# Kernel tuning notes

Measured on AMD Instinct MI355X. Metric: run time of the kernel, lower is better.

Reference implementation:

```python
"""One inference step of a 1-layer hybrid streaming encoder (Griffin-style parallel branches).

Layer (per layer l < DEPTH):
  xn = RMSNorm(x)
  [x_rnn | x_pool | gate_logits] = xn @ w_in        (one combined input projection)
  branch A: causal depthwise conv (width 4) -> RG-LRU (block-diagonal gates, per-token scan)
  branch B: multi-scale causal trailing-mean pooling (windows 2,4,8,16 on 4 channel groups),
            minus the token, per-group linear map, per-channel scale
  merged = sigmoid(g_A) * (A @ w_br_lru) + sigmoid(g_B) * (B @ w_br_pool)
  x = x + merged @ w_out
  x = x + ConvFFN(RMSNorm(x))    (up-projection -> causal depthwise conv width 3 -> GeGLU -> down)
final RMSNorm.

Inputs:
  x_prompt (BATCH, SEQ, D_MODEL)           first SEQ frames of new streams (positions 0..SEQ-1)
  x_sample (DEC_BATCH, DEC_SEQ, D_MODEL)   next frames of running streams (positions PAST_LEN..)
  state_lru_h    (DEPTH, DEC_BATCH, D_RNN)                 RG-LRU hidden state
  state_lru_conv (DEPTH, DEC_BATCH, LRU_CONV-1, D_RNN)     last 3 RG-LRU conv input rows
  state_pool     (DEPTH, DEC_BATCH, POOL_HIST, D_POOL)     last 15 pooling input rows
  state_ffn_conv (DEPTH, DEC_BATCH, FFN_CONV-1, 2*D_FF)    last 2 up-projected FFN rows
  followed by the weights (leading DEPTH axis per layer, norm_final shared).
Output tuple:
  (y_prompt (BATCH, SEQ, D_MODEL), y_sample (DEC_BATCH, DEC_SEQ, D_MODEL),
   new_lru_h_prompt (DEPTH, BATCH, D_RNN), new_lru_conv_prompt (DEPTH, BATCH, 3, D_RNN),
   new_pool_prompt (DEPTH, BATCH, 15, D_POOL), new_ffn_conv_prompt (DEPTH, BATCH, 2, 2*D_FF),
   new_lru_h_sample (DEPTH, DEC_BATCH, D_RNN), new_lru_conv_sample (DEPTH, DEC_BATCH, 3, D_RNN),
   new_pool_sample (DEPTH, DEC_BATCH, 15, D_POOL), new_ffn_conv_sample (DEPTH, DEC_BATCH, 2, 2*D_FF))
"""
import jax, jax.numpy as jnp
from jax import lax

D_MODEL = 1024
BATCH = 8
SEQ = 4096
DEPTH = 1
DEC_BATCH = 16
DEC_SEQ = 16
PAST_LEN = 2048

D_RNN = D_MODEL
N_LRU_BLOCKS = 16
LRU_BLOCK = D_RNN // N_LRU_BLOCKS
LRU_CONV = 4
LRU_C = 8.0
D_POOL = D_MODEL
POOL_WINDOWS = (2, 4, 8, 16)
N_POOL_GROUPS = len(POOL_WINDOWS)
POOL_GROUP = D_POOL // N_POOL_GROUPS
POOL_HIST = max(POOL_WINDOWS) - 1
N_BRANCH = 2
D_IN = D_RNN + D_POOL + N_BRANCH * D_MODEL
D_FF = 3 * D_MODEL
FFN_CONV = 3
EPS = 1e-6


def rmsnorm(x, g):
    xf = x.astype(jnp.float32)
    y = xf * lax.rsqrt(jnp.mean(xf * xf, axis=-1, keepdims=True) + EPS)
    return (y * g.astype(jnp.float32)).astype(x.dtype)


def causal_dwconv(x, prev, w, b):
    width = w.shape[0]
    t_len = x.shape[1]
    buf = jnp.concatenate([prev.astype(x.dtype), x], axis=1)
    y = buf[:, 0:t_len] * w[0]
    for k in range(1, width):
        y = y + buf[:, k:k + t_len] * w[k]
    return y + b, buf[:, -(width - 1):]


def rg_lru(u, h0, w_a, b_a, w_x, b_x, lam):
    bsz, t_len, _ = u.shape
    ub = u.reshape(bsz, t_len, N_LRU_BLOCKS, LRU_BLOCK)
    r = jax.nn.sigmoid(jnp.einsum('btnc,ncd->btnd', ub, w_a).reshape(bsz, t_len, D_RNN) + b_a)
    i = jax.nn.sigmoid(jnp.einsum('btnc,ncd->btnd', ub, w_x).reshape(bsz, t_len, D_RNN) + b_x)
    log_a = (-LRU_C * r.astype(jnp.float32)) * jax.nn.softplus(-lam.astype(jnp.float32))
    a = jnp.exp(log_a)
    mult = jnp.sqrt(-jnp.expm1(2.0 * log_a))
    b = mult * (i * u).astype(jnp.float32)
    b = b.at[:, 0].add(a[:, 0] * h0.astype(jnp.float32))

    def combine(left, right):
        a1, b1 = left
        a2, b2 = right
        return a1 * a2, a2 * b1 + b2

    _, h = lax.associative_scan(combine, (a, b), axis=1)
    return h.astype(u.dtype), h[:, -1]


def multiscale_pool(p, prev, offset, w_pool, scale):
    bsz, t_len, _ = p.shape
    buf = jnp.concatenate([prev.astype(p.dtype), p], axis=1)
    buf_f = buf.astype(jnp.float32)
    cs = jnp.concatenate([jnp.zeros((bsz, 1, D_POOL), jnp.float32), jnp.cumsum(buf_f, axis=1)], axis=1)
    end = cs[:, POOL_HIST + 1:]
    pos = offset + jnp.arange(t_len)
    outs = []
    for g, w in enumerate(POOL_WINDOWS):
        sl = slice(g * POOL_GROUP, (g + 1) * POOL_GROUP)
        start = POOL_HIST + 1 - w
        s = end[..., sl] - cs[:, start:start + t_len, sl]
        cnt = jnp.minimum(pos + 1, w).astype(jnp.float32)[None, :, None]
        outs.append(s / cnt)
    pooled = (jnp.concatenate(outs, axis=-1) - p.astype(jnp.float32)).astype(p.dtype)
    pooled = pooled.reshape(bsz, t_len, N_POOL_GROUPS, POOL_GROUP)
    y = jnp.einsum('btgc,gcd->btgd', pooled, w_pool).reshape(bsz, t_len, D_POOL) * scale
    return y, buf[:, -POOL_HIST:]


def conv_ffn(xn, prev, w_up, w_conv, b_conv, w_down):
    h = xn @ w_up
    h, new_buf = causal_dwconv(h, prev, w_conv, b_conv)
    g, v = h[..., :D_FF], h[..., D_FF:]
    return (jax.nn.gelu(g) * v) @ w_down, new_buf


def trunk_layer(x, h0, lru_buf, pool_buf, ffn_buf, offset,
                norm_mix, w_in, conv_lru_w, conv_lru_b, w_ra, b_ra, w_ix, b_ix, lru_lambda,
                w_pool, pool_scale, w_br_lru, w_br_pool, w_out,
                norm_ffn, w_up, conv_ffn_w, conv_ffn_b, w_down):
    bsz, t_len, _ = x.shape
    xn = rmsnorm(x, norm_mix)
    z = xn @ w_in
    x_rnn = z[..., :D_RNN]
    x_pool = z[..., D_RNN:D_RNN + D_POOL]
    gate_logits = z[..., D_RNN + D_POOL:].reshape(bsz, t_len, N_BRANCH, D_MODEL)
    u, new_lru_buf = causal_dwconv(x_rnn, lru_buf, conv_lru_w, conv_lru_b)
    h, h_last = rg_lru(u, h0, w_ra, b_ra, w_ix, b_ix, lru_lambda)
    pp, new_pool_buf = multiscale_pool(x_pool, pool_buf, offset, w_pool, pool_scale)
    gates = jax.nn.sigmoid(gate_logits)
    merged = gates[:, :, 0] * (h @ w_br_lru) + gates[:, :, 1] * (pp @ w_br_pool)
    x = x + merged @ w_out
    f, new_ffn_buf = conv_ffn(rmsnorm(x, norm_ffn), ffn_buf, w_up, conv_ffn_w, conv_ffn_b, w_down)
    x = x + f
    return x, h_last, new_lru_buf, new_pool_buf, new_ffn_buf


def run_stack(x, st_h, st_lru, st_pool, st_ffn, offset, layer_w, norm_final):
    hs, lrus, pools, ffns = [], [], [], []
    for l in range(DEPTH):
        x, h_last, lb, pb, fb = trunk_layer(x, st_h[l], st_lru[l], st_pool[l], st_ffn[l], offset,
                                           *[w[l] for w in layer_w])
        hs.append(h_last)
        lrus.append(lb)
        pools.append(pb)
        ffns.append(fb)
    return (rmsnorm(x, norm_final), jnp.stack(hs), jnp.stack(lrus), jnp.stack(pools), jnp.stack(ffns))


def setup_inputs(seed: int = 0) -> dict:
    key = jax.random.key(seed)
    ks = jax.random.split(key, 32)

    def nrm(k, shape, scale):
        return jax.random.normal(k, shape, jnp.float32) * scale

    u_lam = jax.random.uniform(ks[12], (DEPTH, D_RNN), jnp.float32, 0.9, 0.999)
    return {
        'x_prompt': nrm(ks[0], (BATCH, SEQ, D_MODEL), 1.0),
        'x_sample': nrm(ks[1], (DEC_BATCH, DEC_SEQ, D_MODEL), 1.0),
        'state_lru_h': nrm(ks[2], (DEPTH, DEC_BATCH, D_RNN), 0.5),
        'state_lru_conv': nrm(ks[3], (DEPTH, DEC_BATCH, LRU_CONV - 1, D_RNN), 1.0),
        'state_pool': nrm(ks[4], (DEPTH, DEC_BATCH, POOL_HIST, D_POOL), 1.0),
        'state_ffn_conv': nrm(ks[5], (DEPTH, DEC_BATCH, FFN_CONV - 1, 2 * D_FF), 1.0),
        'norm_mix': 1.0 + nrm(ks[6], (DEPTH, D_MODEL), 0.02),
        'w_in': nrm(ks[7], (DEPTH, D_MODEL, D_IN), D_MODEL ** -0.5),
        'conv_lru_w': nrm(ks[8], (DEPTH, LRU_CONV, D_RNN), 0.5),
        'conv_lru_b': nrm(ks[9], (DEPTH, D_RNN), 0.02),
        'w_ra': nrm(ks[10], (DEPTH, N_LRU_BLOCKS, LRU_BLOCK, LRU_BLOCK), LRU_BLOCK ** -0.5),
        'b_ra': nrm(ks[11], (DEPTH, D_RNN), 0.02),
        'w_ix': nrm(ks[13], (DEPTH, N_LRU_BLOCKS, LRU_BLOCK, LRU_BLOCK), LRU_BLOCK ** -0.5),
        'b_ix': nrm(ks[14], (DEPTH, D_RNN), 0.02),
        'lru_lambda': jnp.log(u_lam) - jnp.log1p(-u_lam),
        'w_pool': nrm(ks[15], (DEPTH, N_POOL_GROUPS, POOL_GROUP, POOL_GROUP), POOL_GROUP ** -0.5),
        'pool_scale': 1.0 + nrm(ks[16], (DEPTH, D_POOL), 0.02),
        'w_br_lru': nrm(ks[17], (DEPTH, D_RNN, D_MODEL), D_RNN ** -0.5),
        'w_br_pool': nrm(ks[18], (DEPTH, D_POOL, D_MODEL), D_POOL ** -0.5),
        'w_out': nrm(ks[19], (DEPTH, D_MODEL, D_MODEL), D_MODEL ** -0.5),
        'norm_ffn': 1.0 + nrm(ks[20], (DEPTH, D_MODEL), 0.02),
        'w_up': nrm(ks[21], (DEPTH, D_MODEL, 2 * D_FF), D_MODEL ** -0.5),
        'conv_ffn_w': nrm(ks[22], (DEPTH, FFN_CONV, 2 * D_FF), 0.5),
        'conv_ffn_b': nrm(ks[23], (DEPTH, 2 * D_FF), 0.02),
        'w_down': nrm(ks[24], (DEPTH, D_FF, D_MODEL), D_FF ** -0.5),
        'norm_final': 1.0 + nrm(ks[25], (D_MODEL,), 0.02),
    }


def reference(x_prompt, x_sample, state_lru_h, state_lru_conv, state_pool, state_ffn_conv,
              norm_mix, w_in, conv_lru_w, conv_lru_b, w_ra, b_ra, w_ix, b_ix, lru_lambda,
              w_pool, pool_scale, w_br_lru, w_br_pool, w_out,
              norm_ffn, w_up, conv_ffn_w, conv_ffn_b, w_down, norm_final):
    layer_w = (norm_mix, w_in, conv_lru_w, conv_lru_b, w_ra, b_ra, w_ix, b_ix, lru_lambda,
               w_pool, pool_scale, w_br_lru, w_br_pool, w_out,
               norm_ffn, w_up, conv_ffn_w, conv_ffn_b, w_down)
    dt = x_prompt.dtype
    p_h0 = jnp.zeros((DEPTH, BATCH, D_RNN), jnp.float32)
    p_lru0 = jnp.zeros((DEPTH, BATCH, LRU_CONV - 1, D_RNN), dt)
    p_pool0 = jnp.zeros((DEPTH, BATCH, POOL_HIST, D_POOL), dt)
    p_ffn0 = jnp.zeros((DEPTH, BATCH, FFN_CONV - 1, 2 * D_FF), dt)
    y_prompt, p_h, p_lru, p_pool, p_ffn = run_stack(x_prompt, p_h0, p_lru0, p_pool0, p_ffn0, 0,
                                                    layer_w, norm_final)
    y_sample, s_h, s_lru, s_pool, s_ffn = run_stack(x_sample, state_lru_h, state_lru_conv, state_pool,
                                                    state_ffn_conv, PAST_LEN, layer_w, norm_final)
    return (y_prompt, y_sample, p_h, p_lru, p_pool, p_ffn, s_h, s_lru, s_pool, s_ffn)
```

## Files before the change

kernel.hip:

```cpp
#include <hip/hip_runtime.h>
#include <cstdio>
#include <cstdint>
#define MK_ONE_LAUNCH 1
namespace pg8 {
#define PG8_LAS __attribute__((address_space(3)))
typedef unsigned short bf16_t;
typedef short bf16x8 __attribute__((ext_vector_type(8)));
typedef float f32x4 __attribute__((ext_vector_type(4)));
typedef unsigned u32x4 __attribute__((ext_vector_type(4)));
typedef unsigned u32x2 __attribute__((ext_vector_type(2)));
constexpr int BM = 256, BK = 64, HALF = 128, HTB = HALF * BK * 2  , STAGE_BYTES = 8 * HTB, NXCD = 8, WGM = 8;

__host__ __device__ __forceinline__ int lds_byte(int r, int c) { const int st = (r >> 4) * 2 + (c >> 5), rr = r & 15, cc = c & 31, ob = rr * 64 + cc * 2; return st * 1024 + (ob ^ (((ob >> 9) & 1) << 5)); }
__host__ __device__ __forceinline__ void stage_rc(int b, int& R, int& C) { const int st = b / 1024, sb = b % 1024, swz = sb ^ (((sb >> 9) & 1) << 5); R = (st >> 1) * 16 + swz / 64; C = (st & 1) * 32 + (swz % 64) / 2; }
__host__ __device__ __forceinline__ int perm32(int rho) { const int n = rho >> 4, i = rho & 15; return 8 * (i >> 2) + 4 * n + (i & 3); }
__host__ __device__ __forceinline__ int amap_row(int R) { return 128 * (R >> 6) + 8 * (R & 15) + ((R >> 4) & 3); }

struct Unit { int pm, pn; };
struct Gemm { const bf16_t* A; const bf16_t* Bt; int K, lda, ldb; };

struct StaticOrder {
    int nM, nN, nwg, G, c;
    __host__ __device__ void init(int M, int N, int G_, int c_) { nM = M / BM; nN = N / BM; nwg = nM * nN; G = G_; c = c_; }
    __host__ __device__ bool next(int i, Unit& u) const {
// ... 503 lines not shown
#pragma unroll
                for (int bj = 0; bj < 2; ++bj) { const int oc = bj * DFF + gcol + 4 * n;
                    const f32x4 w0 = *(const f32x4*)(cw + oc), w1 = *(const f32x4*)(cw + DUP + oc), w2 = *(const f32x4*)(cw + 2 * DUP + oc), bb = *(const f32x4*)(cb + oc);
                    const f32x4 h = acc[0][bj][m][n] * rs; f32x4 hm1, hm2;
#pragma unroll
                    for (int e = 0; e < 4; ++e) { hm1[e] = __shfl_up(h[e], 1, 16); hm2[e] = __shfl_up(h[e], 2, 16); }
                    if (fr_ < 2) { const f32x4 s1 = *(const f32x4*)(stf + (size_t)(seq * 2 + 1) * DUP + oc); if (fr_ == 0) { hm1 = s1; hm2 = *(const f32x4*)(stf + (size_t)(seq * 2 + 0) * DUP + oc); } else hm2 = s1; }
                    if (fr_ >= 14) *(f32x4*)(ofs + (size_t)(seq * 2 + (fr_ - 14)) * DUP + oc) = h;
                    const f32x4 c = bb + w0 * hm2 + w1 * hm1 + w2 * h;
                    if (bj == 0) gc = c;
                    else { f32x4 a;
#pragma unroll
                        for (int e = 0; e < 4; ++e) a[e] = gelu_tanh(gc[e]) * c[e];
                        pk[2 * n] = pg8::cvt_pk_bf16(a[0], a[1]); pk[2 * n + 1] = pg8::cvt_pk_bf16(a[2], a[3]); } } }
            v4u w; w.x = pk[0]; w.y = pk[1]; w.z = pk[2]; w.w = pk[3];
            *(v4u*)(ACT + row * DFF + gcol) = w;
        }
    }
};
struct EpiUp {
    static constexpr bool PERM = true, AMAP = true, MID = false;
    bf16* ACT; const float* cw; const float* cb; const float* stf; float* ofp; float* ofs; LAS unsigned char* lx; int pm0; bf16* scr; float* HA; float* HB;
    template <int NA, int NB> __device__ __forceinline__ void run(f32x4 (&acc)[NA][NB][4][2], const Unit& u, int, int, int wr, int wc, int fr, int fq) const {
        int pm_ = u.pm, pn_ = u.pn, fr_ = fr, fq_ = fq; asm volatile("" : "+s"(pm_), "+s"(pn_), "+v"(fr_), "+v"(fq_));
        const bool samp = (pm_ == STILE); const int j = pm_ - pm0;
        const LAS float* RS = (const LAS float*)(lx + RS_OFF) + j * 256 + 128 * wr + 8 * fr_;
        const f32x4 rsa = *(const LAS f32x4*)RS, rsb = *(const LAS f32x4*)(RS + 4);
        const float rs[8] = {rsa[0], rsa[1], rsa[2], rsa[3], rsb[0], rsb[1], rsb[2], rsb[3]};
        const int cbase = 32 * wc + 8 * fq_, gcol = 128 * pn_ + cbase;
        const LAS float* Ein = (const LAS float*)(lx + (wr == 0 ? (j == 0 ? EDGE_START_OFF : EDGE_PREV_OFF + 2048 * (j & 1)) : EDGE_MID_OFF));
        LAS float* Eout = (LAS float*)(lx + (wr == 0 ? EDGE_MID_OFF : EDGE_PREV_OFF + 2048 * ((j + 1) & 1)));
        const int seq = samp ? (8 * wr + (fr_ >> 1)) : (pm_ >> 4);
        const bool lastp = (!samp) && !scr && ((pm_ & 15) == 15) && wr == 1 && fr_ == 15;
        if (!samp && fr_ == 15) {
#pragma unroll
            for (int n = 0; n < 2; ++n)
#pragma unroll
                for (int bj = 0; bj < 2; ++bj) { const int cc = bj * 128 + cbase + 4 * n;
                    *(LAS f32x4*)(Eout + cc) = acc[1][bj][2][n] * rs[6]; *(LAS f32x4*)(Eout + 256 + cc) = acc[1][bj][3][n] * rs[7]; } }
        asm volatile("s_waitcnt lgkmcnt(0)" ::: "memory"); __builtin_amdgcn_s_barrier(); asm volatile("" ::: "memory");
        const size_t astr = scr ? 128 : DFF;
        bf16* ap = scr ? scr + (size_t)(128 * wr + 8 * fr_) * 128 + cbase : ACT + (size_t)(pm_ * 256 + 128 * wr + 8 * fr_) * DFF + gcol;
#pragma unroll
        for (int n = 0; n < 2; ++n) {
            f32x4 gc[8];
#pragma unroll
            for (int bj = 0; bj < 2; ++bj) {
                const int cc = bj * 128 + cbase + 4 * n, oc = bj * DFF + gcol + 4 * n;
                const LAS float* cwl = (const LAS float*)(lx + CWL_OFF) + cc;
                const f32x4 w0 = *(const LAS f32x4*)cwl, w1 = *(const LAS f32x4*)(cwl + 256), w2 = *(const LAS f32x4*)(cwl + 512), bb = *(const LAS f32x4*)(cwl + 768);
                const f32x4 h6 = acc[1][bj][2][n] * rs[6], h7 = acc[1][bj][3][n] * rs[7];
                f32x4 hm1, hm2;
#pragma unroll
                for (int e = 0; e < 4; ++e) { hm1[e] = dpp_shr1(h7[e]); hm2[e] = dpp_shr1(h6[e]); }
                if (!samp) {
                    if (fr_ == 0) { hm2 = *(const LAS f32x4*)(Ein + cc); hm1 = *(const LAS f32x4*)(Ein + 256 + cc); }
                    if (lastp) { *(f32x4*)(ofp + (size_t)(seq * 2 + 0) * DUP + oc) = h6; *(f32x4*)(ofp + (size_t)(seq * 2 + 1) * DUP + oc) = h7; }
                    if (j == 3 && wr == 1 && fr_ == 15 && !scr) { float* ha = HA + ((size_t)((pm0 >> 2) + 1) * 24 + pn_) * 512 + cc; *(f32x4*)ha = h6; *(f32x4*)(ha + 256) = h7; }
                    if (j == 0 && wr == 0 && fr_ == 0 && !scr) { float* hb = HB + ((size_t)(pm0 >> 2) * 24 + pn_) * 512 + cc; *(f32x4*)hb = acc[0][bj][0][n] * rs[0]; *(f32x4*)(hb + 256) = acc[0][bj][1][n] * rs[1]; }
                } else {
                    if (!(fr_ & 1)) { hm2 = *(const f32x4*)(stf + (size_t)(seq * 2 + 0) * DUP + oc); hm1 = *(const f32x4*)(stf + (size_t)(seq * 2 + 1) * DUP + oc); }
                    else { *(f32x4*)(ofs + (size_t)(seq * 2 + 0) * DUP + oc) = h6; *(f32x4*)(ofs + (size_t)(seq * 2 + 1) * DUP + oc) = h7; }
                }
                f32x4 p2 = hm2, p1 = hm1;
#pragma unroll
                for (int q = 0; q < 8; ++q) {
                    const f32x4 hq = (q == 6) ? h6 : (q == 7) ? h7 : acc[q >> 2][bj][q & 3][n] * rs[q];
                    const f32x4 c = bb + w0 * p2 + w1 * p1 + w2 * hq;
                    p2 = p1; p1 = hq;
                    if (bj == 0) gc[q] = c;
                    else { f32x4 a;
#pragma unroll
                        for (int e = 0; e < 4; ++e) a[e] = gelu_tanh(gc[q][e]) * c[e];
                        v2u w; w.x = pg8::cvt_pk_bf16(a[0], a[1]); w.y = pg8::cvt_pk_bf16(a[2], a[3]);
                        *(v2u*)(ap + (size_t)q * astr + 4 * n) = w; }
                }
            }
        }
        LDS_WAIT();
    }
};
template <class RowMap>
__device__ __forceinline__ void p0_transpose_item(const float* W, int ldw, int k0, int n0, bf16* WT, size_t ldt, int kcol0, RowMap drow, const float* kscale, LAS float* scr, int lane) {
#pragma unroll 8
    for (int i = 0; i < 32; ++i) { const int kk = 2 * i + (lane >> 5); float v = W[(size_t)(k0 + kk) * ldw + n0 + (lane & 31)]; if (kscale) v *= kscale[k0 + kk]; scr[kk * 33 + (lane & 31)] = v; }
    LDS_WAIT(); asm volatile("" ::: "memory");
    const int c = lane & 7;
#pragma unroll
    for (int j = 0; j < 4; ++j) { const int n = (lane >> 3) + 8 * j; const LAS float* s = scr + (8 * c) * 33 + n;
        v4u o; o.x = pk2(s[0 * 33], s[1 * 33]); o.y = pk2(s[2 * 33], s[3 * 33]); o.z = pk2(s[4 * 33], s[5 * 33]); o.w = pk2(s[6 * 33], s[7 * 33]);
        *(v4u*)(WT + (size_t)drow(n0 + n) * ldt + kcol0 + k0 + 8 * c) = o; }
    LDS_WAIT(); asm volatile("" ::: "memory");
}
struct RowId { __device__ __forceinline__ int operator()(int n) const { return n; } };
struct RowUp { __device__ __forceinline__ int operator()(int n) const { const int half = n >= DFF ? 1 : 0, c = n - half * DFF; return (c >> 7) * 256 + half * 128 + (c & 127); } };

__device__ __forceinline__ void p0_prologue(const KP& p, LAS unsigned char* lds, int vcu, int G, int wave, int lane) {
    LAS float* scr = (LAS float*)(lds + wave * 16384);
    const int gw = vcu * NWAVES + wave, NGW = G * NWAVES;
    unsigned char* ws = p.ws;
    bf16* Win_t = (bf16*)(ws + WS_WIN); bf16* Wg_t = (bf16*)(ws + WS_WG); bf16* Wbp_t = (bf16*)(ws + WS_WBP); bf16* Wpool_b = (bf16*)(ws + WS_WPOOL);
    constexpr int I_IN = (DM / 64) * (DIN / 32), I_SQ = (DM / 64) * (DM / 32), I_G = 32 * 2, I_PC = 4 * 256 * 256 / 512;
    constexpr int NITEMS = I_IN + I_SQ + I_G + I_PC;
    for (int it = gw; it < NITEMS; it += NGW) {
        int r = it;
        if (r < I_IN) { const int nblk = DIN / 32; p0_transpose_item(p.in[I_WIN], DIN, 64 * (r / nblk), 32 * (r % nblk), Win_t, DM, 0, RowId(), nullptr, scr, lane); continue; } r -= I_IN;
        if (r < I_SQ) { const int nblk = DM / 32; p0_transpose_item(p.in[I_WBRP], DM, 64 * (r / nblk), 32 * (r % nblk), Wbp_t, DM, 0, RowId(), p.in[I_PSCALE], scr, lane); continue; } r -= I_SQ;
        if (r < I_G) { const int mat = r >> 1, nb = r & 1; const float* W = (mat < 16 ? p.in[I_WRA] : p.in[I_WIX]) + (size_t)(mat & 15) * 4096;
          p0_transpose_item(W, 64, 0, 32 * nb, Wg_t + (size_t)mat * 4096, 64, 0, RowId(), nullptr, scr, lane); continue; } r -= I_G;
        { const float* s = p.in[I_WPOOL] + (size_t)r * 512 + lane * 8; const f32x4 a = *(const f32x4*)s, b = *(const f32x4*)(s + 4);
          v4u o; o.x = pk2(a[0], a[1]); o.y = pk2(a[2], a[3]); o.z = pk2(b[0], b[1]); o.w = pk2(b[2], b[3]); *(v4u*)(Wpool_b + (size_t)r * 512 + lane * 8) = o; }
    }
    {
        bf16* XN = (bf16*)(ws + WS_R0); const float* g1 = p.in[I_NMIX];
        f32x4 gv[4];
#pragma unroll
        for (int j = 0; j < 4; ++j) gv[j] = *((const f32x4*)g1 + lane + 64 * j);
        for (int m0 = gw; m0 < M; m0 += 2 * NGW) {
            f32x4 v[2][4]; float s[2];
#pragma unroll
            for (int r = 0; r < 2; ++r) { const int m = m0 + r * NGW; s[r] = 0.f;
                if (m < M) { const float* xrow = m < MP ? p.in[I_XP] + (size_t)m * DM : p.in[I_XS] + (size_t)(m - MP) * DM; const f32x4* xr = (const f32x4*)xrow + lane;
#pragma unroll
                    for (int j = 0; j < 4; ++j) v[r][j] = xr[64 * j]; } }
#pragma unroll
            for (int r = 0; r < 2; ++r) { const int m = m0 + r * NGW;
                if (m < M) {
#pragma unroll
                    for (int j = 0; j < 4; ++j) s[r] += (v[r][j][0] * v[r][j][0] + v[r][j][1] * v[r][j][1]) + (v[r][j][2] * v[r][j][2] + v[r][j][3] * v[r][j][3]);
                    const float rstd = 1.0f / sqrtf(wave_sum(s[r]) * (1.f / DM) + EPS);
                    v2u* o8 = (v2u*)(XN + (size_t)m * DM) + lane;
#pragma unroll
                    for (int j = 0; j < 4; ++j) { const f32x4 y = v[r][j] * rstd * gv[j]; v2u o; o.x = pk2(y[0], y[1]); o.y = pk2(y[2], y[3]); o8[64 * j] = o; } } }
        }
    }
}
__device__ __forceinline__ void p1_weights(const KP& p, LAS unsigned char* lds, int gw, int NGW, int wave, int lane) {
    LAS float* scr = (LAS float*)(lds + wave * 16384);
    unsigned char* ws = p.ws;
    bf16* Wcat_t = (bf16*)(ws + WS_WCAT); bf16* Wout_t = (bf16*)(ws + WS_WOUT); bf16* Wup_t = (bf16*)(ws + WS_WUP); bf16* Wdn_t = (bf16*)(ws + WS_WDN);
    constexpr int I_UP = (DM / 64) * (DUP / 32), I_SQ = (DM / 64) * (DM / 32), I_DN = (DFF / 64) * (DM / 32);
    for (int it = gw; it < I_UP + 2 * I_SQ + I_DN; it += NGW) {
        int r = it;
        if (r < I_SQ) { const int nblk = DM / 32; p0_transpose_item(p.in[I_WBRL], DM, 64 * (r / nblk), 32 * (r % nblk), Wcat_t, 2048, 0, RowId(), nullptr, scr, lane); continue; } r -= I_SQ;
        if (r < I_SQ) { const int nblk = DM / 32; p0_transpose_item(p.in[I_WOUT], DM, 64 * (r / nblk), 32 * (r % nblk), Wout_t, DM, 0, RowId(), nullptr, scr, lane); continue; } r -= I_SQ;
        if (r < I_UP) { const int nblk = DUP / 32; p0_transpose_item(p.in[I_WUP], DUP, 64 * (r / nblk), 32 * (r % nblk), Wup_t, DM, 0, RowUp(), p.in[I_NFFN]  , scr, lane); continue; } r -= I_UP;
        { const int nblk = DM / 32; p0_transpose_item(p.in[I_WDN], DM, 64 * (r / nblk), 32 * (r % nblk), Wdn_t, DFF, 0, RowId(), nullptr, scr, lane); }
    }
}

constexpr int XR_OFF = 0, XR_BYTES = 16 * 19 * 128, SEG_OFF = 40960, CIN_OFF = 45056;
template <bool FINAL>
__device__ __forceinline__ void lru_unit(const KP& p, LAS unsigned char* lds, int pm, int n, int tid, int lane, int wave) {
    constexpr bool samp = true;
    const bf16* ZR = (const bf16*)(p.ws + WS_R1); const bf16* Wg_t = (const bf16*)(p.ws + WS_WG);
    typedef float f32x2v __attribute__((ext_vector_type(2)));
    f32x2v* SUMM = (f32x2v*)(p.ws + WS_SUMM);
    bf16* HP = (bf16*)(p.ws + WS_R3);
    LAS unsigned char* XR = lds + XR_OFF; LAS f32x2v* SEG = (LAS f32x2v*)(lds + SEG_OFF); LAS float* CIN = (LAS float*)(lds + CIN_OFF);
    const int t0 = samp ? 0 : 256 * (pm & 15);
    __syncthreads();
    for (int idx = tid; idx < 304 * 8; idx += NWAVES * 64) {
        const int row = idx >> 3, ck = idx & 7, g = row / 19, k = row - g * 19, tt = 16 * g + k - 3;
        v4u v = {0u, 0u, 0u, 0u};
        if (!samp) { if (t0 + tt >= 0) v = *(const v4u*)(ZR + (size_t)(pm * 256 + tt) * 2048 + n * 64 + ck * 8); }
        else if (k < 3) { const float* s = p.in[I_STLC] + (size_t)(g * 3 + k) * DM + n * 64 + ck * 8; const f32x4 a = *(const f32x4*)s, b = *(const f32x4*)(s + 4);
            v.x = pk2(a[0], a[1]); v.y = pk2(a[2], a[3]); v.z = pk2(b[0], b[1]); v.w = pk2(b[2], b[3]); }
        else v = *(const v4u*)(ZR + (size_t)(MP + 16 * g + k - 3) * 2048 + n * 64 + ck * 8);
        *(LAS v4u*)(XR + row * 128 + ck * 16) = v;
    }
    if (FINAL && !samp && tid < 64) {
        const int npre = pm & 15; f32x2v sv[15];
#pragma unroll
        for (int k = 0; k < 15; ++k) sv[k] = (k < npre) ? SUMM[(size_t)(pm - npre + k) * DM + n * 64 + tid] : (f32x2v){1.f, 0.f};
        float c = 0.f;
#pragma unroll
        for (int k = 0; k < 15; ++k) c = sv[k].y + sv[k].x * c;
        CIN[tid] = c;
    }
    __syncthreads();
    const int i16 = lane & 15, fq = lane >> 4;
    const float* cwl = p.in[I_CLW]; const float* cbl = p.in[I_CLB];
    bf16x8 fa[2][2];
#pragma unroll
    for (int ks = 0; ks < 2; ++ks) {
        const int ch0 = 32 * ks + 8 * fq; f32x4 w[4][2], bb[2];
#pragma unroll
        for (int tp = 0; tp < 4; ++tp) { w[tp][0] = *(const f32x4*)(cwl + tp * DM + n * 64 + ch0); w[tp][1] = *(const f32x4*)(cwl + tp * DM + n * 64 + ch0 + 4); }
        bb[0] = *(const f32x4*)(cbl + n * 64 + ch0); bb[1] = *(const f32x4*)(cbl + n * 64 + ch0 + 4);
#pragma unroll
        for (int m = 0; m < 2; ++m) {
            const int tau = 8 * (i16 >> 2) + 4 * m + (i16 & 3), T = 32 * wave + tau, rb = (T >> 4) * 19 + (T & 15);
            f32x4 u0 = bb[0], u1 = bb[1];
#pragma unroll
            for (int tp = 0; tp < 4; ++tp) { const v4u x = *(const LAS v4u*)(XR + (rb + tp) * 128 + ch0 * 2);
                u0 += w[tp][0] * (f32x4){bflo(x.x), bfhi(x.x), bflo(x.y), bfhi(x.y)}; u1 += w[tp][1] * (f32x4){bflo(x.z), bfhi(x.z), bflo(x.w), bfhi(x.w)}; }
            v4u f; f.x = pk2(u0[0], u0[1]); f.y = pk2(u0[2], u0[3]); f.z = pk2(u1[0], u1[1]); f.w = pk2(u1[2], u1[3]);
            fa[m][ks] = __builtin_bit_cast(bf16x8, f);
        }
    }
    float hloc[4][8], pc[4][8], P8[4], H8[4];
    const int T0 = 32 * wave + 8 * fq, rb0 = (T0 >> 4) * 19 + (T0 & 15);
#pragma unroll
    for (int nb = 0; nb < 4; ++nb) {
        const int ch = 16 * nb + i16, gch = n * 64 + ch;
        f32x4 aR[2] = {{0.f, 0.f, 0.f, 0.f}, {0.f, 0.f, 0.f, 0.f}}, aI[2] = {{0.f, 0.f, 0.f, 0.f}, {0.f, 0.f, 0.f, 0.f}};
#pragma unroll
        for (int ks = 0; ks < 2; ++ks) {
            const bf16x8 bR = *(const bf16x8*)(Wg_t + (size_t)(n * 64 + ch) * 64 + 8 * fq + 32 * ks);
// ... 124 lines not shown
            for (int q = 0; q < 8; ++q) {
                const float u = cbv[b2] + c0[b2] * x[q] + c1[b2] * x[q + 1] + c2[b2] * x[q + 2] + c3[b2] * x[q + 3];
                const float r = sigmoidf_fast(aR[q >> 2][q & 3] + bra[b2]), ig = sigmoidf_fast(aI[q >> 2][q & 3] + bix[b2]);
                const float a = __builtin_amdgcn_exp2f(r * c8[b2]);
                const float b = __builtin_amdgcn_sqrtf(fmaxf(__builtin_fmaf(-a, a, 1.0f), 0.f)) * ig * u;
                hl = __builtin_fmaf(a, hl, b); P = P * a; hloc[b2][q] = hl; pc[b2][q] = P; }
            P8[b2] = P; H8[b2] = hl; }
        float Pf[2][4], Hf[2][4];
#pragma unroll
        for (int b2 = 0; b2 < 2; ++b2)
#pragma unroll
            for (int f = 0; f < 4; ++f) { Pf[b2][f] = __shfl(P8[b2], i16 + 16 * f); Hf[b2][f] = __shfl(H8[b2], i16 + 16 * f); }
        if (fq == 0) {
#pragma unroll
            for (int b2 = 0; b2 < 2; ++b2) { float hw = 0.f, pw = 1.f;
#pragma unroll
                for (int f = 0; f < 4; ++f) { hw = __builtin_fmaf(Pf[b2][f], hw, Hf[b2][f]); pw *= Pf[b2][f]; }
                SEG[(tt & 1) * 256 + wave * 32 + 16 * b2 + i16] = (f32x2v){pw, hw}; } }
        if (tt < 15) {
#pragma unroll
            for (int k = 0; k < 5; ++k) { const int idx = tid + k * (NWAVES * 64); if (idx < 259 * 8) *(LAS v4u*)(XN_ + (idx >> 3) * 128 + (idx & 7) * 16) = pf[k]; } }
        LDS_WAIT(); __syncthreads();
#pragma unroll
        for (int b2 = 0; b2 < 2; ++b2) { const int ch = 16 * (2 * hf + b2) + i16, gch = n * 64 + ch;
            float c = cin[b2], call = cin[b2];
#pragma unroll
            for (int w = 0; w < 8; ++w) { const f32x2v sg = SEG[(tt & 1) * 256 + w * 32 + 16 * b2 + i16]; call = __builtin_fmaf(sg.x, call, sg.y); if (w < wave) c = __builtin_fmaf(sg.x, c, sg.y); }
            cin[b2] = call;
#pragma unroll
            for (int f = 0; f < 4; ++f) if (f < fq) c = __builtin_fmaf(Pf[b2][f], c, Hf[b2][f]);
            bf16* hp = HP + (rowbase + 256 * tt + rb0) * 2048 + gch; float hlast = 0.f;
#pragma unroll
            for (int q = 0; q < 8; ++q) { const float h = __builtin_fmaf(pc[b2][q], c, hloc[b2][q]); hp[(size_t)q * 2048] = (bf16)f2bf(h); hlast = h; }
            if (tt == 15 && wave == 7 && fq == 3) p.out[OFF_HP + (size_t)s * DM + gch] = hlast; }
    }
}

__device__ __forceinline__ v4u pool_load8(const KP& p, const bf16* ZR, int pm, int tt, int run, int ch) {
    const bool samp = (pm == STILE); v4u w = {0u, 0u, 0u, 0u};
    if (!samp) { if (256 * (pm & 15) + tt >= 0) w = *(const v4u*)(ZR + (size_t)(pm * 256 + tt) * 2048 + 1024 + ch); }
    else { const int tl = tt - 16 * run;
        if (tl < 0) { const float* s = p.in[I_STPOOL] + (size_t)(run * 15 + 15 + tl) * DM + ch; const f32x4 a = *(const f32x4*)s, b = *(const f32x4*)(s + 4);
            w.x = pk2(a[0], a[1]); w.y = pk2(a[2], a[3]); w.z = pk2(b[0], b[1]); w.w = pk2(b[2], b[3]); }
        else w = *(const v4u*)(ZR + (size_t)(MP + tt) * 2048 + 1024 + ch); }
    return w;
}
__device__ __forceinline__ void unpack8(const v4u w, float (&v)[8]) { v[0] = bflo(w.x); v[1] = bfhi(w.x); v[2] = bflo(w.y); v[3] = bfhi(w.y); v[4] = bflo(w.z); v[5] = bfhi(w.z); v[6] = bflo(w.w); v[7] = bfhi(w.w); }
template <int W> __device__ __forceinline__ void pool_unit_w(const KP& p, int pm, int g, int tid) {
    const bf16* ZR = (const bf16*)(p.ws + WS_R1); bf16* HP = (bf16*)(p.ws + WS_R3);
    const bool samp = (pm == STILE);
    const int oct = tid & 31, run = tid >> 5, ch = 256 * g + 8 * oct;
#pragma unroll 1
    for (int hf = 0; hf < 2; ++hf) {
        const int tf = 16 * run + 8 * hf;
        const int pos0 = samp ? PAST : 256 * (pm & 15) + tf;
        v4u raw[W - 1 + 8];
#pragma unroll
        for (int r = 0; r < W - 1 + 8; ++r) raw[r] = pool_load8(p, ZR, pm, tf - (W - 1) + r, run, ch);
        float s[8];
#pragma unroll
        for (int e = 0; e < 8; ++e) s[e] = 0.f;
#pragma unroll
        for (int r = 0; r < W - 1; ++r) { float v[8]; unpack8(raw[r], v);
#pragma unroll
            for (int e = 0; e < 8; ++e) s[e] += v[e]; }
#pragma unroll
        for (int i = 0; i < 8; ++i) {
            const int cnt = min(pos0 + i + 1, W); const float inv = 1.0f / (float)cnt; float o[8], v[8], vo[8]; unpack8(raw[W - 1 + i], v); unpack8(raw[i], vo);
#pragma unroll
            for (int e = 0; e < 8; ++e) { s[e] += v[e]; o[e] = s[e] * inv - v[e]; }
            v4u ow; ow.x = pk2(o[0], o[1]); ow.y = pk2(o[2], o[3]); ow.z = pk2(o[4], o[5]); ow.w = pk2(o[6], o[7]);
            *(v4u*)(HP + (size_t)(pm * 256 + tf + i) * 2048 + 1024 + ch) = ow;
#pragma unroll
            for (int e = 0; e < 8; ++e) s[e] -= vo[e];
        }
    }
}
__device__ __forceinline__ void pool_unit(const KP& p, int pm, int g, int tid) {
    if (g == 0) pool_unit_w<2>(p, pm, g, tid); else if (g == 1) pool_unit_w<4>(p, pm, g, tid); else if (g == 2) pool_unit_w<8>(p, pm, g, tid); else pool_unit_w<16>(p, pm, g, tid);
}
__device__ __forceinline__ void state_copy(const KP& p, int gtid, int gthreads) {
    const bf16* ZR = (const bf16*)(p.ws + WS_R1);
    constexpr int N1 = NBATCH * 3 * DM, N2 = NBATCH * 15 * DM, N3 = SBATCH * 3 * DM, N4 = SBATCH * 15 * DM;
    for (int i = gtid; i < N1 + N2 + N3 + N4; i += gthreads) {
        int r = i; size_t row, col; float* dst;
        if (r < N1) { const int b = r / (3 * DM), k = (r / DM) % 3, c = r % DM; row = (size_t)b * SEQ + SEQ - 3 + k; col = c; dst = p.out + OFF_LCP + r; }
        else if ((r -= N1) < N2) { const int b = r / (15 * DM), k = (r / DM) % 15, c = r % DM; row = (size_t)b * SEQ + SEQ - 15 + k; col = 1024 + c; dst = p.out + OFF_PLP + r; }
        else if ((r -= N2) < N3) { const int b = r / (3 * DM), k = (r / DM) % 3, c = r % DM; row = (size_t)MP + b * SSEQ + SSEQ - 3 + k; col = c; dst = p.out + OFF_LCS + r; }
        else { r -= N3; const int b = r / (15 * DM), k = (r / DM) % 15, c = r % DM; row = (size_t)MP + b * SSEQ + SSEQ - 15 + k; col = 1024 + c; dst = p.out + OFF_PLS + r; }
        *dst = __builtin_bit_cast(float, (unsigned)ZR[row * 2048 + col] << 16);
    }
}

template <int MODE = 0> __device__ __forceinline__ void strip_pre(const KP& p, LAS unsigned char* lds, int pm0, int pn, int cnt, int tid, int lane, int wave) {
    const float* SSQ = (const float*)(p.ws + WS_SSQ); const bf16* XG2 = (const bf16*)(p.ws + WS_R1); const bf16* Wup_t = (const bf16*)(p.ws + WS_WUP);
    LAS float* RS = (LAS float*)(lds + RS_OFF); LAS float* ES = (LAS float*)(lds + EDGE_START_OFF); LAS float* CWL = (LAS float*)(lds + CWL_OFF);
    __syncthreads();
#pragma unroll
    for (int k = 0; k < 2; ++k) { const int idx = tid + k * (NWAVES * 64), vec = idx >> 8, col = idx & 255, oc = (col >> 7) * DFF + 128 * pn + (col & 127);
        CWL[idx] = vec < 3 ? p.in[I_CFW][(size_t)vec * DUP + oc] : p.in[I_CFB][oc]; }
    if (MODE != 2) for (int i = tid; i < cnt * 256; i += NWAVES * 64) RS[i] = row_rs(SSQ, (size_t)pm0 * 256 + i);
    ES[tid] = 0.f;
    __syncthreads();
}

__device__ __forceinline__ void strip_fix(const KP& p, int gtid, int gthreads) {
    const float* HA = (const float*)(p.ws + WS_HA); const float* HB = (const float*)(p.ws + WS_HB); bf16* ACT = (bf16*)(p.ws + WS_R2);
    const float* cw = p.in[I_CFW]; const float* cb = p.in[I_CFB];
    for (int i = gtid; i < 32 * 24 * 128; i += gthreads) {
        const int c = i & 127, sp = i >> 7, pn = sp % 24, sr = sp / 24;
        if ((sr & 3) == 0) continue;
        const float* ha = HA + (size_t)sp * 512; const float* hb = HB + (size_t)sp * 512;
        float hg[4], hv[4];
        hg[0] = ha[c]; hg[1] = ha[256 + c]; hg[2] = hb[c]; hg[3] = hb[256 + c];
        hv[0] = ha[128 + c]; hv[1] = ha[384 + c]; hv[2] = hb[128 + c]; hv[3] = hb[384 + c];
        const int og = 128 * pn + c, ov = DFF + og;
        const float g0 = cw[og], g1 = cw[DUP + og], g2 = cw[2 * DUP + og], gb = cb[og], v0 = cw[ov], v1 = cw[DUP + ov], v2 = cw[2 * DUP + ov], vb = cb[ov];
#pragma unroll
        for (int t = 0; t < 2; ++t) { const float cg = gb + g0 * hg[t] + g1 * hg[t + 1] + g2 * hg[t + 2], cv = vb + v0 * hv[t] + v1 * hv[t + 1] + v2 * hv[t + 2];
            ACT[((size_t)sr * 1024 + t) * DFF + og] = (bf16)f2bf(gelu_tanh(cg) * cv); }
    }
}

__device__ __forceinline__ void final_norm(const KP& p, int gw, int NGW, int lane) {
    const float* SSQ2 = (const float*)(p.ws + WS_SSQ2); const float* gf = p.in[I_NFIN];
    f32x4 gv[4];
#pragma unroll
    for (int j = 0; j < 4; ++j) gv[j] = *((const f32x4*)gf + lane + 64 * j);
    for (int m = gw; m < M; m += NGW) {
        const float sv = (lane < 32) ? SSQ2[(size_t)m * 32 + lane] : 0.f;
        const float rstd = 1.0f / sqrtf(wave_sum(sv) * (1.f / DM) + EPS);
        f32x4* yr = (f32x4*)(p.out + OFF_Y + (size_t)m * DM) + lane;
#pragma unroll
        for (int j = 0; j < 4; ++j) { const f32x4 v = yr[64 * j]; yr[64 * j] = v * rstd * gv[j]; }
    }
}
#ifndef MK_ONE_LAUNCH
#define MK_ONE_LAUNCH 1
#endif
#ifndef PG8_SP2
#define PG8_SP2 true
#endif
#ifndef PG8_ALIGN
#define PG8_ALIGN true
#endif
#ifndef FUSE_FINAL
#define FUSE_FINAL 1
#endif
constexpr int N_PHASES = 11;
__global__ void __launch_bounds__(NWAVES * 64, 2) mk_fwd(KP p) {
    extern __shared__ __attribute__((aligned(16))) unsigned char lds_raw[];
    LAS unsigned char* lds = (LAS unsigned char*)lds_raw;
    const int tid = threadIdx.x, lane = tid & 63, wave = __builtin_amdgcn_readfirstlane(tid >> 6);
    const int G = gridDim.x, bx = blockIdx.x, vcu = (G % 8 == 0) ? (bx % 8) * (G / 8) + bx / 8 : bx;
    volatile LAS unsigned* MISC = (volatile LAS unsigned*)(lds + MISC_OFF);
    if (tid < 32) MISC[tid] = 0u;
    __syncthreads();
    unsigned* ctl = (unsigned*)(p.ws + WS_CTL);
    const int lo = p.ph_lo, hi = p.ph_hi;
    XcdBarrier bar; bar.bar = ctl + CW_BAR; bar.x = 0; bar.st = MISC + 8;
    if (hi - lo > 1) bar = xcd_barrier_post(ctl + CW_BAR, MISC + 8);
#ifndef PH_MASK
#define PH_MASK 0xfff
#endif
#define IN(k) (((PH_MASK >> (k)) & 1) && lo <= (k) && (k) < hi)
#ifndef REP_MASK
#define REP_MASK 0
#endif
#define PH(k) if (IN(k)) for (int rep_ = 0; rep_ <= ((REP_MASK >> (k)) & 1); ++rep_)
#define REPBAR() do { if (rep_) xcd_barrier(bar); } while (0)
#define SEAM(k) do { if (IN(k) && IN((k) + 1)) xcd_barrier(bar); } while (0)
    unsigned char* ws = p.ws;
    bf16* XN = (bf16*)(ws + WS_R0); bf16* MG = (bf16*)(ws + WS_R0); bf16* ZR = (bf16*)(ws + WS_R1); bf16* XG2 = (bf16*)(ws + WS_R1);
    bf16* GT = (bf16*)(ws + WS_R2); bf16* HP = (bf16*)(ws + WS_R3); bf16* ACT = (bf16*)(ws + WS_R2);
    bf16* Win_t = (bf16*)(ws + WS_WIN); bf16* Wcat_t = (bf16*)(ws + WS_WCAT); bf16* Wout_t = (bf16*)(ws + WS_WOUT); bf16* Wup_t = (bf16*)(ws + WS_WUP); bf16* Wdn_t = (bf16*)(ws + WS_WDN);
    float* SSQ = (float*)(ws + WS_SSQ); float* SSQ2 = (float*)(ws + WS_SSQ2);
    float* Y = p.out + OFF_Y;

    PH(0) { REPBAR(); p0_prologue(p, lds, vcu, G, wave, lane); }
    SEAM(0);
    PH(1) { REPBAR();
        pg8::Gemm g{XN, Win_t, DM, DM, DM}; pg8::StaticOrder S; S.init(MP, DIN, G, bx);
        EpiZ E{ZR, GT};
        for (int su = bx; su < 64; su += G) pg8::sub_gemm<1>(lds, g, STILE, su >> 2, (su >> 1) & 1, su & 1, E);
        pg8::gemm_phase<EpiZ, pg8::StaticOrder, PG8_ALIGN, PG8_SP2>(lds, g, S, E);
        if (G > 64) { if (bx >= 64) p1_weights(p, lds, (bx - 64) * NWAVES + wave, (G - 64) * NWAVES, wave, lane); } else p1_weights(p, lds, bx * NWAVES + wave, G * NWAVES, wave, lane);
    }
    SEAM(1);
    PH(2) { REPBAR();
        state_copy(p, bx * NWAVES * 64 + tid, G * NWAVES * 64);
        for (int su = bx; su < 64; su += G) {
            const int g_ = su >> 4, q = su & 15; pg8::Gemm gw_{(const bf16*)(ws + WS_WBP) + 256 * g_, (const bf16*)(ws + WS_WPOOL) + (size_t)g_ * 65536, 256, DM, 256};
            EpiW EW{Wcat_t + 1024 + 256 * g_}; pg8::sub_gemm<1>(lds, gw_, q >> 2, 0, (q >> 1) & 1, q & 1, EW); }
        for (int t = bx; t < NBATCH * 32; t += G) lru_task(p, lds, t >> 5, (t >> 1) & 15, t & 1, tid, lane, wave);
        for (int L = bx; L < 16 + NTILE * 4; L += G) {
            if (L < 16) lru_unit<true>(p, lds, STILE, L, tid, lane, wave);
            else { const int r = L - 16; pool_unit(p, r >> 2, r & 3, tid); }
        }
    }
    if (IN(2) && IN(4)) xcd_barrier(bar);
    PH(4) { REPBAR();
        pg8::Gemm g{HP, Wcat_t, 2048, 2048, 2048}; pg8::StaticOrder S; S.init(MP, DM, G, bx);
        EpiBr E{GT, MG};
        pg8::gemm_phase<EpiBr, pg8::StaticOrder, PG8_ALIGN, PG8_SP2>(lds, g, S, E);
        for (int su = bx; su < 16; su += G) pg8::sub_gemm<1>(lds, g, STILE, su >> 2, (su >> 1) & 1, su & 1, E);
    }
    if (IN(4) && IN(6)) xcd_barrier(bar);
    PH(6) { REPBAR();
        pg8::Gemm g{MG, Wout_t, DM, DM, DM}; pg8::StaticOrder S; S.init(MP, DM, G, bx);
        EpiRes<false> E{p.in[I_XP], p.in[I_XS], Y, XG2, SSQ};
        pg8::gemm_phase<EpiRes<false>, pg8::StaticOrder, PG8_ALIGN, PG8_SP2>(lds, g, S, E);
        for (int su = bx; su < 16; su += G) pg8::sub_gemm<1>(lds, g, STILE, su >> 2, (su >> 1) & 1, su & 1, E);
    }
    SEAM(6);
    PH(7) { REPBAR();
        pg8::Gemm g{XG2, Wup_t, DM, DM, DM};
        { EpiUpS ES{ACT, p.in[I_CFW], p.in[I_CFB], p.in[I_STFFN], p.out + OFF_FCS, SSQ};
          for (int su = bx; su < 48; su += G) pg8::sub_gemm<2>(lds, g, STILE, su >> 1, su & 1, 0, ES); }
        for (int sidx = vcu; sidx < 768; sidx += G) {
            const int rg = sidx >> 8, v = sidx & 255, x = v >> 5, w = v & 31, pm0 = 4 * (4 * x + (w >> 3)), pn = 8 * rg + (w & 7);
            strip_pre(p, lds, pm0, pn, 4, tid, lane, wave);
            pg8::StripOrder S{pm0, pn, 4};
            EpiUp E{ACT, p.in[I_CFW], p.in[I_CFB], p.in[I_STFFN], p.out + OFF_FCP, p.out + OFF_FCS, lds, pm0, nullptr, (float*)(ws + WS_HA), (float*)(ws + WS_HB)};
            pg8::gemm_phase<EpiUp, pg8::StripOrder, true, PG8_SP2>(lds, g, S, E);
        }
    }
    SEAM(7);
    PH(8) { REPBAR(); strip_fix(p, bx * NWAVES * 64 + tid, G * NWAVES * 64); }
    SEAM(8);
    const bool fuse_final = (G == 256) && FUSE_FINAL;
    PH(9) { REPBAR();
        pg8::Gemm g{ACT, Wdn_t, DFF, DFF, DFF}; pg8::StaticOrder S; S.init(MP, DM, G, bx);
        if (fuse_final) {
            EpiFinal E{Y, XG2, p.in[I_NFIN], SSQ2, ctl + CW_PANEL, ctl + CW_BAR + XB_TMO, lds};
            pg8::gemm_phase<EpiFinal, pg8::StaticOrder, true  , PG8_SP2>(lds, g, S, E);
            for (int su = bx; su < 16; su += G) pg8::sub_gemm<1>(lds, g, STILE, su >> 2, (su >> 1) & 1, su & 1, E);
        } else {
            EpiRes<true> E{nullptr, nullptr, Y, XG2, SSQ2};
            pg8::gemm_phase<EpiRes<true>, pg8::StaticOrder, PG8_ALIGN, PG8_SP2>(lds, g, S, E);
            for (int su = bx; su < 16; su += G) pg8::sub_gemm<1>(lds, g, STILE, su >> 2, (su >> 1) & 1, su & 1, E);
        }
    }
#ifndef EXP
#define EXP 0
#endif
#if EXP != 0
    if (lo == 11) {
#if EXP == 1
        pg8::Gemm g{XG2, Wup_t, DM, DM, DM};
        for (int sidx = vcu; sidx < 768; sidx += G) {
            const int rg = sidx >> 8, v = sidx & 255, x = v >> 5, w = v & 31, pm0 = 4 * (4 * x + (w >> 3)), pn = 8 * rg + (w & 7);
            pg8::StripOrder S{pm0, pn, 4}; EpiNull<true> E;
            pg8::gemm_phase<EpiNull<true>, pg8::StripOrder, true, PG8_SP2>(lds, g, S, E);
        }
#elif EXP == 2
        pg8::Gemm g{XN, Win_t, DM, DM, DM}; pg8::StaticOrder S; S.init(MP, DIN, G, bx); EpiNull<false> E;
        pg8::gemm_phase<EpiNull<false>, pg8::StaticOrder, PG8_ALIGN, PG8_SP2>(lds, g, S, E);
#elif EXP == 3
        pg8::Gemm g{XG2, Wup_t, DM, DM, DM}; pg8::StaticOrder S; S.init(MP, DUP, G, bx); EpiNull<true> E;
        pg8::gemm_phase<EpiNull<true>, pg8::StaticOrder, true, PG8_SP2>(lds, g, S, E);
#elif EXP == 5
        pg8::Gemm g{XN, Win_t, DM, DM, DM}; pg8::StaticOrder S; S.init(MP, DIN, G, bx); EpiZScratch E{HP + (size_t)bx * 65536};
        pg8::gemm_phase<EpiZScratch, pg8::StaticOrder, PG8_ALIGN, PG8_SP2>(lds, g, S, E);
#elif EXP == 6
        pg8::Gemm g{XG2, Wup_t, DM, DM, DM};
        for (int sidx = vcu; sidx < 768; sidx += G) {
            const int rg = sidx >> 8, v = sidx & 255, x = v >> 5, w = v & 31, pm0 = 4 * (4 * x + (w >> 3)), pn = 8 * rg + (w & 7);
            strip_pre(p, lds, pm0, pn, 4, tid, lane, wave);
            pg8::StripOrder S{pm0, pn, 4};
// ... 64 lines not shown
```

Baseline: 1.386 ms.

## Batch global loads in transpose, rmsnorm and state copy; reorder weight prep for odd blocks

The weight transpose helper now issues all 32 global loads into registers before scaling and writing to LDS, which gives more memory-level parallelism. The prologue RMSNorm processes four rows per wave per iteration instead of two, and the state copy gathers four elements before any stores. In phase 1, odd-indexed extra blocks do their weight-transpose work before their GEMM tiles instead of after, which staggers the load across blocks. These changes raise register pressure and alter load balance within the phase.

```diff
diff --git a/kernel.hip b/kernel.hip
--- a/kernel.hip
+++ b/kernel.hip
@@ -609,8 +609,14 @@
 };
 template <class RowMap>
 __device__ __forceinline__ void p0_transpose_item(const float* W, int ldw, int k0, int n0, bf16* WT, size_t ldt, int kcol0, RowMap drow, const float* kscale, LAS float* scr, int lane) {
-#pragma unroll 8
-    for (int i = 0; i < 32; ++i) { const int kk = 2 * i + (lane >> 5); float v = W[(size_t)(k0 + kk) * ldw + n0 + (lane & 31)]; if (kscale) v *= kscale[k0 + kk]; scr[kk * 33 + (lane & 31)] = v; }
+    float tv[32];
+#pragma unroll
+    for (int i = 0; i < 32; ++i) { const int kk = 2 * i + (lane >> 5); tv[i] = W[(size_t)(k0 + kk) * ldw + n0 + (lane & 31)]; }
+    if (kscale) {
+#pragma unroll
+        for (int i = 0; i < 32; ++i) tv[i] *= kscale[k0 + 2 * i + (lane >> 5)]; }
+#pragma unroll
+    for (int i = 0; i < 32; ++i) scr[(2 * i + (lane >> 5)) * 33 + (lane & 31)] = tv[i];
     LDS_WAIT(); asm volatile("" ::: "memory");
     const int c = lane & 7;
 #pragma unroll
@@ -643,15 +649,15 @@
         f32x4 gv[4];
 #pragma unroll
         for (int j = 0; j < 4; ++j) gv[j] = *((const f32x4*)g1 + lane + 64 * j);
-        for (int m0 = gw; m0 < M; m0 += 2 * NGW) {
-            f32x4 v[2][4]; float s[2];
-#pragma unroll
-            for (int r = 0; r < 2; ++r) { const int m = m0 + r * NGW; s[r] = 0.f;
+        for (int m0 = gw; m0 < M; m0 += 4 * NGW) {
+            f32x4 v[4][4]; float s[4];
+#pragma unroll
+            for (int r = 0; r < 4; ++r) { const int m = m0 + r * NGW; s[r] = 0.f;
                 if (m < M) { const float* xrow = m < MP ? p.in[I_XP] + (size_t)m * DM : p.in[I_XS] + (size_t)(m - MP) * DM; const f32x4* xr = (const f32x4*)xrow + lane;
 #pragma unroll
                     for (int j = 0; j < 4; ++j) v[r][j] = xr[64 * j]; } }
 #pragma unroll
-            for (int r = 0; r < 2; ++r) { const int m = m0 + r * NGW;
+            for (int r = 0; r < 4; ++r) { const int m = m0 + r * NGW;
                 if (m < M) {
 #pragma unroll
                     for (int j = 0; j < 4; ++j) s[r] += (v[r][j][0] * v[r][j][0] + v[r][j][1] * v[r][j][1]) + (v[r][j][2] * v[r][j][2] + v[r][j][3] * v[r][j][3]);
@@ -942,13 +948,19 @@
 __device__ __forceinline__ void state_copy(const KP& p, int gtid, int gthreads) {
     const bf16* ZR = (const bf16*)(p.ws + WS_R1);
     constexpr int N1 = NBATCH * 3 * DM, N2 = NBATCH * 15 * DM, N3 = SBATCH * 3 * DM, N4 = SBATCH * 15 * DM;
-    for (int i = gtid; i < N1 + N2 + N3 + N4; i += gthreads) {
-        int r = i; size_t row, col; float* dst;
-        if (r < N1) { const int b = r / (3 * DM), k = (r / DM) % 3, c = r % DM; row = (size_t)b * SEQ + SEQ - 3 + k; col = c; dst = p.out + OFF_LCP + r; }
-        else if ((r -= N1) < N2) { const int b = r / (15 * DM), k = (r / DM) % 15, c = r % DM; row = (size_t)b * SEQ + SEQ - 15 + k; col = 1024 + c; dst = p.out + OFF_PLP + r; }
-        else if ((r -= N2) < N3) { const int b = r / (3 * DM), k = (r / DM) % 3, c = r % DM; row = (size_t)MP + b * SSEQ + SSEQ - 3 + k; col = c; dst = p.out + OFF_LCS + r; }
-        else { r -= N3; const int b = r / (15 * DM), k = (r / DM) % 15, c = r % DM; row = (size_t)MP + b * SSEQ + SSEQ - 15 + k; col = 1024 + c; dst = p.out + OFF_PLS + r; }
-        *dst = __builtin_bit_cast(float, (unsigned)ZR[row * 2048 + col] << 16);
+    constexpr int NT = N1 + N2 + N3 + N4;
+    for (int i0 = gtid; i0 < NT; i0 += 4 * gthreads) {
+        unsigned short raw[4]; float* dsts[4];
+#pragma unroll
+        for (int k = 0; k < 4; ++k) { const int i = i0 + k * gthreads; raw[k] = 0; dsts[k] = nullptr;
+            if (i < NT) { int r = i; size_t row, col; float* dst;
+                if (r < N1) { const int b = r / (3 * DM), kk = (r / DM) % 3, c = r % DM; row = (size_t)b * SEQ + SEQ - 3 + kk; col = c; dst = p.out + OFF_LCP + r; }
+                else if ((r -= N1) < N2) { const int b = r / (15 * DM), kk = (r / DM) % 15, c = r % DM; row = (size_t)b * SEQ + SEQ - 15 + kk; col = 1024 + c; dst = p.out + OFF_PLP + r; }
+                else if ((r -= N2) < N3) { const int b = r / (3 * DM), kk = (r / DM) % 3, c = r % DM; row = (size_t)MP + b * SSEQ + SSEQ - 3 + kk; col = c; dst = p.out + OFF_LCS + r; }
+                else { r -= N3; const int b = r / (15 * DM), kk = (r / DM) % 15, c = r % DM; row = (size_t)MP + b * SSEQ + SSEQ - 15 + kk; col = 1024 + c; dst = p.out + OFF_PLS + r; }
+                raw[k] = ZR[row * 2048 + col]; dsts[k] = dst; } }
+#pragma unroll
+        for (int k = 0; k < 4; ++k) if (dsts[k]) *dsts[k] = __builtin_bit_cast(float, (unsigned)raw[k] << 16);
     }
 }
 
@@ -1042,9 +1054,11 @@
     PH(1) { REPBAR();
         pg8::Gemm g{XN, Win_t, DM, DM, DM}; pg8::StaticOrder S; S.init(MP, DIN, G, bx);
         EpiZ E{ZR, GT};
+        const bool wfirst = (G > 64) && bx >= 64 && (bx & 1);
         for (int su = bx; su < 64; su += G) pg8::sub_gemm<1>(lds, g, STILE, su >> 2, (su >> 1) & 1, su & 1, E);
+        if (wfirst) { p1_weights(p, lds, (bx - 64) * NWAVES + wave, (G - 64) * NWAVES, wave, lane); __syncthreads(); }
         pg8::gemm_phase<EpiZ, pg8::StaticOrder, PG8_ALIGN, PG8_SP2>(lds, g, S, E);
-        if (G > 64) { if (bx >= 64) p1_weights(p, lds, (bx - 64) * NWAVES + wave, (G - 64) * NWAVES, wave, lane); } else p1_weights(p, lds, bx * NWAVES + wave, G * NWAVES, wave, lane);
+        if (G > 64) { if (bx >= 64 && !wfirst) p1_weights(p, lds, (bx - 64) * NWAVES + wave, (G - 64) * NWAVES, wave, lane); } else p1_weights(p, lds, bx * NWAVES + wave, G * NWAVES, wave, lane);
     }
     SEAM(1);
     PH(2) { REPBAR();
```

Result: faster. 1.347 ms (-2.8%).
